# Performance work log

Hardware: AMD Instinct MI355X
Metric: run time of the kernel (lower is better)

Reference implementation:

```python
import jax, jax.numpy as jnp
from jax import lax
import numpy as np

D_MODEL = 1024
BATCH = 4
SEQ = 4096
DEPTH = 2

GRID_W = 64
CTX_LEN = 256
HEAD_DIM = 64
ROPE_BASE = 10000.0
EPS = 1e-6
NEG = -1e30
A_Q_HEADS = D_MODEL // (2 * HEAD_DIM)
A_KV_HEADS = 2
WINDOW = 128
BLOCK = 128
B_DV = 128
B_DK = 64
B_HEADS = D_MODEL // (2 * B_DV)
GATE_RANK = 16
GATE_TAU = 16.0
GLA_CHUNK = 64
C_HEADS = D_MODEL // HEAD_DIM
NA_ROWS = 8
NA_COLS = 16
NA_QCOLS = 16
NA_KCOLS = 32
D_FF = -(-8 * D_MODEL // (3 * 256)) * 256

A_Q = A_Q_HEADS * HEAD_DIM
A_KV = A_KV_HEADS * HEAD_DIM
B_QK = B_HEADS * B_DK
B_V = B_HEADS * B_DV
AB_SIZES = (A_Q, A_KV, A_KV, B_QK, B_QK, B_V, B_V, GATE_RANK, GATE_RANK)
AB_SPLITS = [int(s) for s in np.cumsum(AB_SIZES)[:-1]]
AB_IN = int(sum(AB_SIZES))
AB_OUT = A_Q + B_V
N_EVEN = (DEPTH + 1) // 2
N_ODD = DEPTH // 2


def rms_norm(x, g):
    xf = x.astype(jnp.float32)
    y = xf * lax.rsqrt(jnp.mean(xf * xf, axis=-1, keepdims=True) + EPS)
    return (y * g.astype(jnp.float32)).astype(x.dtype)


def to_heads(t, n):
    b, s, _ = t.shape
    return t.reshape(b, s, n, -1).transpose(0, 2, 1, 3)


def from_heads(t):
    b, n, s, d = t.shape
    return t.transpose(0, 2, 1, 3).reshape(b, s, n * d)


def axial_angles(T):
    nf = HEAD_DIM // 4
    inv = ROPE_BASE ** (-jnp.arange(nf, dtype=jnp.float32) / nf)
    t = jnp.arange(T)
    row = (t // GRID_W).astype(jnp.float32)
    col = (t % GRID_W).astype(jnp.float32)
    return row[:, None] * inv[None, :], col[:, None] * inv[None, :]


def rope_2d(t, ang_r, ang_c):
    half = t.shape[-1] // 2
    def rot(u, ang):
        u1, u2 = jnp.split(u, 2, axis=-1)
        cos = jnp.cos(ang).astype(u.dtype)
        sin = jnp.sin(ang).astype(u.dtype)
        return jnp.concatenate([u1 * cos - u2 * sin, u2 * cos + u1 * sin], axis=-1)
    return jnp.concatenate([rot(t[..., :half], ang_r), rot(t[..., half:], ang_c)], axis=-1)


def window_attention(q, k, v, qc, kc, vc, sink, need_ctx):
    b, hq, T, dh = q.shape
    hkv = k.shape[1]
    g = hq // hkv
    nb = T // BLOCK
    scale = dh ** -0.5
    qb = q.reshape(b, hkv, g, nb, BLOCK, dh)

    def band(t):
        tp = jnp.pad(t, ((0, 0), (0, 0), (BLOCK, BLOCK), (0, 0))).reshape(b, hkv, nb + 2, BLOCK, dh)
        return jnp.concatenate([tp[:, :, :-2], tp[:, :, 1:-1], tp[:, :, 2:]], axis=3)

    kb, vb = band(k), band(v)
    s_loc = jnp.einsum('bhgnqd,bhnkd->bhgnqk', qb, kb).astype(jnp.float32) * scale
    qpos = jnp.arange(nb)[:, None] * BLOCK + jnp.arange(BLOCK)[None, :]
    kpos = (jnp.arange(nb)[:, None] - 1) * BLOCK + jnp.arange(3 * BLOCK)[None, :]
    valid = ((jnp.abs(qpos[:, :, None] - kpos[:, None, :]) <= WINDOW)
             & (kpos >= 0)[:, None, :] & (kpos < T)[:, None, :])
    s_loc = jnp.where(valid, s_loc, NEG)
    s_ctx = jnp.einsum('bhgnqd,bhld->bhgnql', qb, kc).astype(jnp.float32) * scale
    sink_f = sink.astype(jnp.float32).reshape(1, hkv, g, 1, 1, 1)
    sink_l = jnp.broadcast_to(sink_f, s_loc.shape[:-1] + (1,))
    p = jax.nn.softmax(jnp.concatenate([s_loc, s_ctx, sink_l], axis=-1), axis=-1)
    nk = 3 * BLOCK
    L = kc.shape[2]
    o = (jnp.einsum('bhgnqk,bhnkd->bhgnqd', p[..., :nk].astype(v.dtype), vb)
         + jnp.einsum('bhgnql,bhld->bhgnqd', p[..., nk:nk + L].astype(v.dtype), vc))
    o = o.reshape(b, hq, T, dh)
    oc = None
    if need_ctx:
        qcb = qc.reshape(b, hkv, g, L, dh)
        sc = jnp.einsum('bhgqd,bhkd->bhgqk', qcb, kc).astype(jnp.float32) * scale
        sink_c = jnp.broadcast_to(sink.astype(jnp.float32).reshape(1, hkv, g, 1, 1), sc.shape[:-1] + (1,))
        pc = jax.nn.softmax(jnp.concatenate([sc, sink_c], axis=-1), axis=-1)
        oc = jnp.einsum('bhgqk,bhkd->bhgqd', pc[..., :L].astype(vc.dtype), vc).reshape(b, hq, L, dh)
    return o, oc


def gla_chunked(q, k, v, log_a, s0):
    b, h, T, dk = q.shape
    dv = v.shape[-1]
    n = T // GLA_CHUNK
    r = lambda t: t.reshape(b, h, n, GLA_CHUNK, t.shape[-1])
    q, k, v, la = r(q), r(k), r(v), r(log_a)
    cum = jnp.cumsum(la, axis=3)
    cum_last = cum[:, :, :, -1:, :]
    qg = q * jnp.exp(cum)
    kg = k * jnp.exp(-cum)
    kd = k * jnp.exp(cum_last - cum)
    causal = jnp.tril(jnp.ones((GLA_CHUNK, GLA_CHUNK), dtype=bool))
    att = jnp.where(causal, jnp.einsum('bhncd,bhnsd->bhncs', qg, kg), 0.0)
    o = jnp.einsum('bhncs,bhnsv->bhncv', att, v)
    ds = jnp.einsum('bhncd,bhncv->bhndv', kd, v)
    decay = jnp.exp(cum_last[:, :, :, 0, :])

    def step(s, inp):
        dcy, d = inp
        return dcy[..., None] * s + d, s

    s_fin, s_in = lax.scan(step, s0, (jnp.moveaxis(decay, 2, 0), jnp.moveaxis(ds, 2, 0)))
    s_in = jnp.moveaxis(s_in, 0, 2)
    o = o + jnp.einsum('bhncd,bhndv->bhncv', qg, s_in)
    return o.reshape(b, h, T, dv), s_fin


def gla_final_state(k, v, log_a):
    cum = jnp.cumsum(log_a, axis=2)
    kd = k * jnp.exp(cum[:, :, -1:, :] - cum)
    return jnp.einsum('bhtd,bhtv->bhdv', kd, v)


def bidir_gla(q, k, v, lf, lb, qc, kc, vc, lfc, lbc, need_ctx):
    flip = lambda t: t[:, :, ::-1]
    b, h, _, dk = q.shape
    dv = v.shape[-1]
    oc = None
    if need_ctx:
        zero = jnp.zeros((b, h, dk, dv), jnp.float32)
        oc_f, sc_f = gla_chunked(qc, kc, vc, lfc, zero)
        oc_b, sc_b = gla_chunked(flip(qc), flip(kc), flip(vc), flip(lbc), zero)
        oc = oc_f + flip(oc_b)
    else:
        sc_f = gla_final_state(kc, vc, lfc)
        sc_b = gla_final_state(flip(kc), flip(vc), flip(lbc))
    o_f, _ = gla_chunked(q, k, v, lf, sc_f)
    o_b, _ = gla_chunked(flip(q), flip(k), flip(v), flip(lb), sc_b)
    return o_f + flip(o_b), oc


def parallel_window_gla(hl, hc, w_in, w_out, sink, gf_w, gf_b, gb_w, gb_b, norm_g, ang_r, ang_c, need_ctx):
    def project(h):
        aq, ak, av, bq, bk, bv, bo, rf, rb = jnp.split(h @ w_in, AB_SPLITS, axis=-1)
        log_f = jax.nn.log_sigmoid((rf @ gf_w + gf_b).astype(jnp.float32)) / GATE_TAU
        log_b = jax.nn.log_sigmoid((rb @ gb_w + gb_b).astype(jnp.float32)) / GATE_TAU
        a = (to_heads(aq, A_Q_HEADS), to_heads(ak, A_KV_HEADS), to_heads(av, A_KV_HEADS))
        g = (to_heads(bq, B_HEADS).astype(jnp.float32) * B_DK ** -0.5,
             to_heads(bk, B_HEADS).astype(jnp.float32),
             to_heads(bv, B_HEADS).astype(jnp.float32),
             to_heads(log_f, B_HEADS), to_heads(log_b, B_HEADS))
        return a, g, bo

    (aq, ak, av), (bq, bk, bv, lf, lb), bo = project(hl)
    (aqc, akc, avc), (bqc, bkc, bvc, lfc, lbc), boc = project(hc)
    aq = rope_2d(aq, ang_r, ang_c)
    ak = rope_2d(ak, ang_r, ang_c)
    oa, oac = window_attention(aq, ak, av, aqc, akc, avc, sink, need_ctx)
    ob, obc = bidir_gla(bq, bk, bv, lf, lb, bqc, bkc, bvc, lfc, lbc, need_ctx)

    def gla_out(o, og):
        o = o * lax.rsqrt(jnp.mean(o * o, axis=-1, keepdims=True) + EPS)
        o = o * norm_g.astype(jnp.float32).reshape(B_HEADS, 1, B_DV)
        return from_heads(o).astype(og.dtype) * jax.nn.silu(og)

    yl = jnp.concatenate([from_heads(oa), gla_out(ob, bo)], axis=-1) @ w_out
    yc = None
    if need_ctx:
        yc = jnp.concatenate([from_heads(oac), gla_out(obc, boc)], axis=-1) @ w_out
    return yl, yc


def neighbourhood_attention(q, k, v, kc, vc, rel_bias):
    b, h, T, dh = q.shape
    rows = T // GRID_W
    kh = min(NA_ROWS, rows)
    scale = dh ** -0.5
    n_seg = GRID_W // NA_QCOLS
    kg = k.reshape(b, h, rows, GRID_W, dh)
    vg = v.reshape(b, h, rows, GRID_W, dh)
    qcol = np.arange(GRID_W).reshape(n_seg, NA_QCOLS)
    cs = np.clip(qcol - NA_COLS // 2, 0, GRID_W - NA_COLS)
    seg_start = np.clip(np.arange(n_seg) * NA_QCOLS - NA_COLS // 2, 0, GRID_W - NA_KCOLS)
    keycol = seg_start[:, None] + np.arange(NA_KCOLS)[None, :]
    col_ok = (keycol[:, None, :] >= cs[:, :, None]) & (keycol[:, None, :] < cs[:, :, None] + NA_COLS)
    col_off = np.clip(keycol[:, None, :] - qcol[:, :, None] + NA_COLS - 1, 0, 2 * NA_COLS - 2)
    bias_cols = rel_bias.astype(jnp.float32)[:, :, col_off]
    col_ok = jnp.asarray(col_ok)[:, :, None, :]

    def row_block(args):
        r, q_row = args
        rs = jnp.clip(r - kh // 2, 0, rows - kh)
        k_seg = lax.dynamic_slice_in_dim(kg, rs, kh, axis=2)[:, :, :, keycol]
        v_seg = lax.dynamic_slice_in_dim(vg, rs, kh, axis=2)[:, :, :, keycol]
        q_seg = q_row.reshape(b, h, n_seg, NA_QCOLS, dh)
        s = jnp.einsum('bhjqd,bhrjkd->bhjqrk', q_seg, k_seg).astype(jnp.float32) * scale
        row_off = rs + jnp.arange(kh) - r + NA_ROWS - 1
        bias = bias_cols[:, row_off].transpose(0, 2, 3, 1, 4)
        s = jnp.where(col_ok, s + bias[None], NEG)
        s_loc = s.reshape(b, h, n_seg, NA_QCOLS, kh * NA_KCOLS)
        s_ctx = jnp.einsum('bhjqd,bhld->bhjql', q_seg, kc).astype(jnp.float32) * scale
        p = jax.nn.softmax(jnp.concatenate([s_loc, s_ctx], axis=-1), axis=-1)
        nloc = kh * NA_KCOLS
        p_loc = p[..., :nloc].reshape(b, h, n_seg, NA_QCOLS, kh, NA_KCOLS).astype(v.dtype)
        o = (jnp.einsum('bhjqrk,bhrjkd->bhjqd', p_loc, v_seg)
             + jnp.einsum('bhjql,bhld->bhjqd', p[..., nloc:].astype(vc.dtype), vc))
        return o.reshape(b, h, GRID_W, dh)

    q_rows = jnp.moveaxis(q.reshape(b, h, rows, GRID_W, dh), 2, 0)
    out = lax.map(row_block, (jnp.arange(rows), q_rows))
    return jnp.moveaxis(out, 0, 2).reshape(b, h, T, dh)


def neighbourhood_mixer(hl, hc, w_in, w_out, rel_bias, need_ctx):
    q, k, v = [to_heads(t, C_HEADS) for t in jnp.split(hl @ w_in, 3, axis=-1)]
    qc, kc, vc = [to_heads(t, C_HEADS) for t in jnp.split(hc @ w_in, 3, axis=-1)]
    yl = from_heads(neighbourhood_attention(q, k, v, kc, vc, rel_bias)) @ w_out
    yc = None
    if need_ctx:
        sc = jnp.einsum('bhqd,bhkd->bhqk', qc, kc).astype(jnp.float32) * HEAD_DIM ** -0.5
        pc = jax.nn.softmax(sc, axis=-1).astype(vc.dtype)
        yc = from_heads(jnp.einsum('bhqk,bhkd->bhqd', pc, vc)) @ w_out
    return yl, yc
# ... rest of the reference not shown
```

## Files before the change

### kernel.hip

```cpp
#include <hip/hip_runtime.h>
#include <hip/hip_cooperative_groups.h>
#include <cstdio>
#include <cstdint>
namespace cg = cooperative_groups;
namespace pg8 {
#define PG8_LAS __attribute__((address_space(3)))
typedef unsigned short bf16_t;
typedef short bf16x8 __attribute__((ext_vector_type(8)));
typedef float f32x4 __attribute__((ext_vector_type(4)));
typedef unsigned u32x4 __attribute__((ext_vector_type(4)));
constexpr int BM = 256, BK = 64, HALF = 128, HTB = HALF * BK * 2  , STAGE_BYTES = 8 * HTB, NXCD = 8, WGM = 8;

__host__ __device__ __forceinline__ int lds_byte(int r, int c) { const int st = (r >> 4) * 2 + (c >> 5), rr = r & 15, cc = c & 31, ob = rr * 64 + cc * 2; return st * 1024 + (ob ^ (((ob >> 9) & 1) << 5)); }
__host__ __device__ __forceinline__ void stage_rc(int b, int& R, int& C) { const int st = b / 1024, sb = b % 1024, swz = sb ^ (((sb >> 9) & 1) << 5); R = (st >> 1) * 16 + swz / 64; C = (st & 1) * 32 + (swz % 64) / 2; }
__host__ __device__ __forceinline__ int perm32(int rho) { const int n = rho >> 4, i = rho & 15; return 8 * (i >> 2) + 4 * n + (i & 3); }

struct Unit { int pm, pn; };
struct Gemm { const bf16_t* A; const bf16_t* Bt; int M, N, K; };

struct StaticOrder {
    int nM, nN, nwg, G, c;
    __host__ __device__ void init(int M, int N, int G_, int c_) { nM = M / BM; nN = N / BM; nwg = nM * nN; G = G_; c = c_; }
    __host__ __device__ bool next(int i, Unit& u) const {
        const long L = (long)i * G + c; if (L >= nwg) return false;
        int wgid = (int)L; { const int q = nwg / NXCD, r = nwg % NXCD, xcd = wgid % NXCD, off = wgid / NXCD; wgid = (xcd < r ? xcd * (q + 1) : r * (q + 1) + (xcd - r) * q) + off; }
        const int nig = WGM * nN, gid = wgid / nig, fm = gid * WGM, gsz = (nM - fm) < WGM ? (nM - fm) : WGM;
        u.pm = fm + ((wgid % nig) % gsz); u.pn = (wgid % nig) / gsz; return true;
    }
    __device__ __forceinline__ void a_ready(const Unit&) const {}
    __device__ __forceinline__ void done(const Unit&) const {}
};

__device__ __forceinline__ unsigned cvt_pk_bf16(float lo, float hi) { unsigned r; asm volatile("v_cvt_pk_bf16_f32 %0, %1, %2" : "=v"(r) : "v"(lo), "v"(hi)); return r; }
template <class Epi, class Sched, bool ALIGN_EPI = false, bool SP2 = false>
__device__ __forceinline__ void gemm_phase(PG8_LAS unsigned char* lds, const Gemm g, const Sched& S, const Epi& E) {
    const int tid = threadIdx.x, wid = __builtin_amdgcn_readfirstlane(tid >> 6), lane = tid & 63, wr = wid >> 2, wc = wid & 3, fr = lane & 15, fq = lane >> 4;
    const int K = g.K, nt = K / BK;
    unsigned voffA[2], voffB[2];
#pragma unroll
    for (int i = 0; i < 2; ++i) { int R, C; stage_rc(tid * 16 + i * 8192, R, C); const int Rb = Epi::PERM ? ((R & ~31) + perm32(R & 31)) : R;
        voffA[i] = (unsigned)(R * K + C) * 2u; voffB[i] = (unsigned)(Rb * K + C) * 2u; }
    const size_t kstep = (size_t)(BK * 2);
    const size_t hstep = (size_t)HALF * K * 2;
    const size_t tstep = 2 * hstep;
    const unsigned ldsw = (unsigned)wid * 1024u;
    const int aoff = lds_byte(wr * 64 + fr, fq * 8), boff = lds_byte(wc * 32 + fr, fq * 8);
#define PG8_SA(b, h) (((b) * 2 + (h)) * HTB)
#define PG8_SB(b, h) ((4 + (b) * 2 + (h)) * HTB)
#define PG8_STAGE(bufoff, gbase, voff) do { _Pragma("unroll") for (int _i = 0; _i < 2; ++_i) \
        __builtin_amdgcn_global_load_lds((const unsigned*)((const char*)(gbase) + (voff)[_i]), (PG8_LAS unsigned*)(lds + (bufoff) + ldsw + _i * 8192), 16, 0, 0); } while (0)
#define PG8_LDA(dst, b, h) do { _Pragma("unroll") for (int m = 0; m < 4; ++m) _Pragma("unroll") for (int k = 0; k < 2; ++k) dst[m][k] = *(const PG8_LAS bf16x8*)(lds + PG8_SA(b, h) + aoff + m * 2048 + k * 1024); } while (0)
#define PG8_LDB(dst, b, h) do { _Pragma("unroll") for (int n = 0; n < 2; ++n) _Pragma("unroll") for (int k = 0; k < 2; ++k) dst[n][k] = *(const PG8_LAS bf16x8*)(lds + PG8_SB(b, h) + boff + n * 2048 + k * 1024); } while (0)
#define PG8_MMA(ai, bj, At, Bt) do { __builtin_amdgcn_s_setprio(1); _Pragma("unroll") for (int m = 0; m < 4; ++m) _Pragma("unroll") for (int n = 0; n < 2; ++n) _Pragma("unroll") for (int k = 0; k < 2; ++k) \
        acc[ai][bj][m][n] = __builtin_amdgcn_mfma_f32_16x16x32_bf16(Bt[n][k], At[m][k], acc[ai][bj][m][n], 0, 0, 0); __builtin_amdgcn_s_setprio(0); } while (0)
#define PG8_WAIT_V(n) asm volatile("s_waitcnt vmcnt(" #n ")" ::: "memory")
#define PG8_WAIT_L(n) asm volatile("s_waitcnt lgkmcnt(" #n ")" ::: "memory")
#define PG8_BAR __builtin_amdgcn_s_barrier()
#define PG8_SCHED __builtin_amdgcn_sched_barrier(0)
    Unit cur, nxt; int ui = 0;
    if (!S.next(0, cur)) return;
    f32x4 acc[2][2][4][2];
#pragma unroll
    for (int a = 0; a < 2; ++a)
#pragma unroll
        for (int b = 0; b < 2; ++b)
#pragma unroll
            for (int m = 0; m < 4; ++m)
#pragma unroll
                for (int n = 0; n < 2; ++n) acc[a][b][m][n] = (f32x4){0.f, 0.f, 0.f, 0.f};
    bf16x8 At[4][2], B0[2][2], B1[2][2];
// ... 141 lines not shown
            __builtin_amdgcn_fence(__ATOMIC_ACQUIRE, "agent");
            xb_add(&bar[XB_XGEN(b.x)], 1u);
            asm volatile("s_waitcnt vmcnt(0)" ::: "memory");
        } else {
            XB_SPIN(xb_ld(&bar[XB_XGEN(b.x)]) == gen, bar);
            __builtin_amdgcn_fence(__ATOMIC_ACQUIRE, "agent");
            asm volatile("s_waitcnt vmcnt(0)" ::: "memory");
        }
    }
    __syncthreads();
}

#define DI __device__ __forceinline__
#define LAS __attribute__((address_space(3)))
typedef unsigned short bf16;
typedef short bf16x8 __attribute__((ext_vector_type(8)));
typedef float f32x4 __attribute__((ext_vector_type(4)));
typedef unsigned u32x4 __attribute__((ext_vector_type(4)));
typedef unsigned u32x2 __attribute__((ext_vector_type(2)));

#ifndef COOP
#define COOP 1
#endif

constexpr int D = 1024, NBATCH = 4, SEQ = 4096, CTXL = 256, NLAT = NBATCH * SEQ, NCTX = NBATCH * CTXL, MT = NLAT + NCTX;
constexpr int FF = 2816, KEYS = SEQ + CTXL;
constexpr int LDP0 = 2560, LDP1 = 3072;
constexpr int C_AQ = 0, C_AK = 512, C_AV = 640, C_BQ = 768, C_BK = 1024, C_BV = 1280, C_BO = 1792, C_RF = 2304, C_RB = 2320;
constexpr float LOG2E = 1.4426950408889634f, EPS = 1e-6f;
constexpr int NCHUNK = 68;

constexpr size_t MiB = 1u << 20;
constexpr size_t WS_CTL = 0, WS_MOD = 1 * MiB, WS_XC = 2 * MiB, WS_WABI = 6 * MiB, WS_WABO = 11 * MiB, WS_WFI = 13 * MiB, WS_WFO = 35 * MiB, WS_WNI = 46 * MiB, WS_WNO = 52 * MiB;
constexpr size_t WS_HO = 54 * MiB, WS_YF = 88 * MiB, WS_P = 122 * MiB, WS_STC = 224 * MiB, WS_DEC = 228 * MiB, WS_END = 229 * MiB;
constexpr int LDS_BYTES = 147456;
constexpr int NWAVES = 8, NTHR = 512;

DI float bf2f(unsigned short h) { return __uint_as_float(((unsigned)h) << 16); }
DI unsigned pk2(float lo, float hi) { return pg8::cvt_pk_bf16(lo, hi); }
DI float wave_sum(float v) {
#pragma unroll
    for (int o = 1; o < 64; o <<= 1) v += __shfl_xor(v, o);
    return v;
}
DI float fast_exp2(float x) { return __builtin_amdgcn_exp2f(x); }
DI float silu_f(float g) { return g * __builtin_amdgcn_rcpf(1.0f + __expf(-g)); }
DI void unpack8(const bf16x8 v, float (&o)[8]) {
#pragma unroll
    for (int i = 0; i < 8; ++i) o[i] = bf2f((unsigned short)v[i]);
}
DI bf16x8 pack8(const float (&p)[8]) {
    u32x4 w; w.x = pk2(p[0], p[1]); w.y = pk2(p[2], p[3]); w.z = pk2(p[4], p[5]); w.w = pk2(p[6], p[7]);
    return __builtin_bit_cast(bf16x8, w);
}
#define MFMA16(a, b, c) __builtin_amdgcn_mfma_f32_16x16x32_bf16((a), (b), (c), 0, 0, 0)

struct EpiStore {
    static constexpr bool PERM = true, AFTER_DRAIN = false;
    bf16* O; int ldc;
    DI void operator()(const pg8::f32x4 (&acc)[2][2][4][2], const pg8::Unit& u, int wr, int wc, int fr, int fq) const {
        const int row0 = u.pm * 256 + wr * 64 + fr, col0 = u.pn * 256 + wc * 32 + 8 * fq;
#pragma unroll
        for (int ai = 0; ai < 2; ++ai)
#pragma unroll
            for (int m = 0; m < 4; ++m) { bf16* rowp = O + (size_t)(row0 + ai * 128 + m * 16) * ldc + col0;
#pragma unroll
                for (int bj = 0; bj < 2; ++bj) { const pg8::f32x4 v0 = acc[ai][bj][m][0], v1 = acc[ai][bj][m][1];
                    u32x4 w; w.x = pk2(v0[0], v0[1]); w.y = pk2(v0[2], v0[3]); w.z = pk2(v1[0], v1[1]); w.w = pk2(v1[2], v1[3]);
                    *(u32x4*)(rowp + bj * 128) = w; } }
    }
};
struct EpiSwiglu {
    static constexpr bool PERM = true, AFTER_DRAIN = false;
    bf16* O; int ldc;
    DI void operator()(const pg8::f32x4 (&acc)[2][2][4][2], const pg8::Unit& u, int wr, int wc, int fr, int fq) const {
        const int row0 = u.pm * 256 + wr * 64 + fr, col0 = u.pn * 128 + wc * 32 + 8 * fq;
#pragma unroll
        for (int ai = 0; ai < 2; ++ai)
#pragma unroll
            for (int m = 0; m < 4; ++m) { bf16* rowp = O + (size_t)(row0 + ai * 128 + m * 16) * ldc + col0;
                const pg8::f32x4 g0 = acc[ai][0][m][0], g1 = acc[ai][0][m][1], u0 = acc[ai][1][m][0], u1 = acc[ai][1][m][1];
                u32x4 w; w.x = pk2(silu_f(g0[0]) * u0[0], silu_f(g0[1]) * u0[1]); w.y = pk2(silu_f(g0[2]) * u0[2], silu_f(g0[3]) * u0[3]);
                w.z = pk2(silu_f(g1[0]) * u1[0], silu_f(g1[1]) * u1[1]); w.w = pk2(silu_f(g1[2]) * u1[2], silu_f(g1[3]) * u1[3]);
                *(u32x4*)rowp = w; }
    }
};

struct Args { const float* in[23]; float* out; unsigned char* ws; int ph_lo, ph_hi; };
enum { I_X = 0, I_C, I_CTX, I_CCTX, I_WMOD, I_BMOD, I_GMPRE, I_GMPOST, I_GFPRE, I_GFPOST, I_WFI, I_WFO, I_ABWI, I_ABWO, I_SINK, I_GFW, I_GFB, I_GBW, I_GBB, I_GNORM, I_NAWI, I_NAWO, I_RELB };

DI void transpose_item(const float* W, int K, int N, bf16* WT, int k0, int n0, int drow0, LAS float* scr, int lane) {
#pragma unroll 8
    for (int i = 0; i < 32; ++i) { const int kk = 2 * i + (lane >> 5); scr[kk * 33 + (lane & 31)] = W[(size_t)(k0 + kk) * N + n0 + (lane & 31)]; }
    asm volatile("s_waitcnt lgkmcnt(0)" ::: "memory");
    const int c = lane & 7;
#pragma unroll
    for (int j = 0; j < 4; ++j) { const int n = (lane >> 3) + 8 * j; const LAS float* s = scr + (8 * c) * 33 + n;
        u32x4 o; o.x = pk2(s[0 * 33], s[1 * 33]); o.y = pk2(s[2 * 33], s[3 * 33]); o.z = pk2(s[4 * 33], s[5 * 33]); o.w = pk2(s[6 * 33], s[7 * 33]);
        *(u32x4*)(WT + (size_t)(drow0 + n) * K + k0 + 8 * c) = o; }
    asm volatile("s_waitcnt lgkmcnt(0)" ::: "memory");
}
DI void xpose_plain(const float* W, int K, int N, bf16* WT, int item, LAS float* scr, int lane) {
    const int nblk = N / 32, kb = item / nblk, nb = item % nblk;
    transpose_item(W, K, N, WT, 64 * kb, 32 * nb, 32 * nb, scr, lane);
}
DI void xpose_ffnin(const float* W, bf16* WT, int item, LAS float* scr, int lane) {
    const int nblk = 5632 / 32, kb = item / nblk, nb = item % nblk, n0 = 32 * nb;
    const int bj = n0 >= FF ? 1 : 0, cc = n0 - bj * FF, drow0 = 256 * (cc >> 7) + 128 * bj + (cc & 127);
    transpose_item(W, 1024, 5632, WT, 64 * kb, n0, drow0, scr, lane);
}

DI void phase_prologue(const Args& a, LAS unsigned char* lds, int tid, int lane, int wave) {
    unsigned char* ws = a.ws;
    {
        LAS float* sl = (LAS float*)lds;
        LAS float* red = (LAS float*)(lds + 32768);
        for (int i = tid; i < 5 * 1024; i += NTHR) { const int s = i >> 10, k = i & 1023; const float v = s < 4 ? a.in[I_C][s * 1024 + k] : a.in[I_CCTX][k]; sl[i] = v / (1.0f + __expf(-v)); }
        __syncthreads();
// ... 7 lines not shown
#pragma unroll
                for (int s = 0; s < 5; ++s) acc[s] += sl[s * 1024 + kb + k] * w; }
#pragma unroll
            for (int s = 0; s < 5; ++s) red[(wave * 5 + s) * 64 + lane] = acc[s];
            __syncthreads();
            if (tid < 320) { const int s = tid >> 6, l = tid & 63; float t = 0.f;
#pragma unroll
                for (int w = 0; w < 8; ++w) t += red[(w * 5 + s) * 64 + l];
                const int c2 = (u % 96) * 64 + l;
                ((float*)(ws + WS_MOD))[(size_t)(layer * 5 + s) * 6144 + c2] = t + a.in[I_BMOD][layer * 6144 + c2]; }
            __syncthreads();
        }
        __syncthreads();
    }
    LAS float* scr = (LAS float*)(lds + wave * 16384);
    const int gw = blockIdx.x * NWAVES + wave, NGW = gridDim.x * NWAVES;
    constexpr int I_1 = 16 * 73, I_2 = 16 * 32, I_3 = 16 * 176, I_4 = 44 * 32, I_5 = 16 * 96, I_6 = 16 * 32;
    constexpr int NITEMS = I_1 + I_2 + 2 * I_3 + 2 * I_4 + I_5 + I_6;
    for (int it = gw; it < NITEMS; it += NGW) {
        int r = it;
        if (r < I_1) { xpose_plain(a.in[I_ABWI], 1024, 2336, (bf16*)(ws + WS_WABI), r, scr, lane); continue; } r -= I_1;
        if (r < I_2) { xpose_plain(a.in[I_ABWO], 1024, 1024, (bf16*)(ws + WS_WABO), r, scr, lane); continue; } r -= I_2;
        if (r < I_3) { xpose_ffnin(a.in[I_WFI], (bf16*)(ws + WS_WFI), r, scr, lane); continue; } r -= I_3;
        if (r < I_3) { xpose_ffnin(a.in[I_WFI] + (size_t)1024 * 5632, (bf16*)(ws + WS_WFI) + (size_t)5632 * 1024, r, scr, lane); continue; } r -= I_3;
        if (r < I_4) { xpose_plain(a.in[I_WFO], FF, 1024, (bf16*)(ws + WS_WFO), r, scr, lane); continue; } r -= I_4;
        if (r < I_4) { xpose_plain(a.in[I_WFO] + (size_t)FF * 1024, FF, 1024, (bf16*)(ws + WS_WFO) + (size_t)1024 * FF, r, scr, lane); continue; } r -= I_4;
        if (r < I_5) { xpose_plain(a.in[I_NAWI], 1024, 3072, (bf16*)(ws + WS_WNI), r, scr, lane); continue; } r -= I_5;
        xpose_plain(a.in[I_NAWO], 1024, 1024, (bf16*)(ws + WS_WNO), r, scr, lane);
    }
    { u32x4* z = (u32x4*)((bf16*)(ws + WS_WABI) + (size_t)2336 * 1024); const u32x4 zero = {0u, 0u, 0u, 0u};
      for (int i = blockIdx.x * NTHR + tid; i < 224 * 128; i += gridDim.x * NTHR) z[i] = zero; }
}

DI void row_op(const float* xsrc, const bf16* y, const float* gpost, const float* gate, float* xdst,
               const float* gpre, const float* shift, const float* scale, bf16* hdst, int lane) {
    f32x4 v[4];
#pragma unroll
    for (int j = 0; j < 4; ++j) v[j] = *((const f32x4*)xsrc + lane + 64 * j);
    if (y) {
        f32x4 yv[4]; float s = 0.f;
#pragma unroll
        for (int j = 0; j < 4; ++j) { const u32x2 w = *((const u32x2*)y + lane + 64 * j);
            yv[j] = (f32x4){__uint_as_float(w.x << 16), __uint_as_float(w.x & 0xffff0000u), __uint_as_float(w.y << 16), __uint_as_float(w.y & 0xffff0000u)};
            s += (yv[j].x * yv[j].x + yv[j].y * yv[j].y) + (yv[j].z * yv[j].z + yv[j].w * yv[j].w); }
        const float rstd = __builtin_amdgcn_rsqf(wave_sum(s) * (1.0f / D) + EPS);
#pragma unroll
        for (int j = 0; j < 4; ++j) { const f32x4 gp = *((const f32x4*)gpost + lane + 64 * j), gt = *((const f32x4*)gate + lane + 64 * j);
            v[j] = v[j] + gt * (yv[j] * rstd * gp); }
    }
    if (xdst) {
#pragma unroll
        for (int j = 0; j < 4; ++j) *((f32x4*)xdst + lane + 64 * j) = v[j];
    }
    if (hdst) {
        float s = 0.f;
#pragma unroll
        for (int j = 0; j < 4; ++j) s += (v[j].x * v[j].x + v[j].y * v[j].y) + (v[j].z * v[j].z + v[j].w * v[j].w);
        const float rstd = __builtin_amdgcn_rsqf(wave_sum(s) * (1.0f / D) + EPS);
#pragma unroll
        for (int j = 0; j < 4; ++j) { const f32x4 gp = *((const f32x4*)gpre + lane + 64 * j), sh = *((const f32x4*)shift + lane + 64 * j), sc = *((const f32x4*)scale + lane + 64 * j);
            const f32x4 h = v[j] * rstd * gp * (sc + 1.0f) + sh;
            u32x2 w; w.x = pk2(h.x, h.y); w.y = pk2(h.z, h.w);
            *((u32x2*)hdst + lane + 64 * j) = w; }
    }
}
DI void phase_rows(const Args& a, int mode, int layer, int lane, int wave) {
    unsigned char* ws = a.ws;
    const float* MOD = (const float*)(ws + WS_MOD);
    bf16* H = (bf16*)(ws + WS_HO); const bf16* YF = (const bf16*)(ws + WS_YF); float* XC = (float*)(ws + WS_XC);
    const int gw = blockIdx.x * NWAVES + wave, NGW = gridDim.x * NWAVES;
    const int nrows = (layer == 0) ? MT : NLAT;
    for (int m = gw; m < nrows; m += NGW) {
        const bool lat = m < NLAT; const int s = lat ? (m >> 12) : 4;
        const float* mod = MOD + (size_t)(layer * 5 + s) * 6144;
        float* xcur = lat ? a.out + (size_t)m * D : XC + (size_t)(m - NLAT) * D;
        if (mode == 0) {
            const float* xin = lat ? a.in[I_X] + (size_t)m * D : a.in[I_CTX] + (size_t)(m - NLAT) * D;
            row_op(xin, nullptr, nullptr, nullptr, nullptr, a.in[I_GMPRE], mod, mod + 1024, H + (size_t)m * D, lane);
        } else if (mode == 1) {
            const float* xin = (layer == 0) ? (lat ? a.in[I_X] + (size_t)m * D : a.in[I_CTX] + (size_t)(m - NLAT) * D) : xcur;
            row_op(xin, YF + (size_t)m * D, a.in[I_GMPOST] + layer * D, mod + 2048, xcur, a.in[I_GFPRE] + layer * D, mod + 3072, mod + 4096, H + (size_t)m * D, lane);
        } else {
            if (layer == 0) { const float* mod1 = MOD + (size_t)(5 + s) * 6144;
                row_op(xcur, YF + (size_t)m * D, a.in[I_GFPOST], mod + 5120, xcur, a.in[I_GMPRE] + D, mod1, mod1 + 1024, H + (size_t)m * D, lane); }
            else row_op(xcur, YF + (size_t)m * D, a.in[I_GFPOST] + D, mod + 5120, xcur, nullptr, nullptr, nullptr, nullptr, lane);
        }
    }
}

DI float xmax_quads(float x) {
    unsigned u = __float_as_uint(x);
    auto r = __builtin_amdgcn_permlane16_swap(u, u, false, false);
    u = __float_as_uint(fmaxf(__uint_as_float(r[0]), __uint_as_float(r[1])));
    auto r2 = __builtin_amdgcn_permlane32_swap(u, u, false, false);
    return fmaxf(__uint_as_float(r2[0]), __uint_as_float(r2[1]));
}
DI float xsum_quads(float x) {
    unsigned u = __float_as_uint(x);
    auto r = __builtin_amdgcn_permlane16_swap(u, u, false, false);
    u = __float_as_uint(__uint_as_float(r[0]) + __uint_as_float(r[1]));
    auto r2 = __builtin_amdgcn_permlane32_swap(u, u, false, false);
    return __uint_as_float(r2[0]) + __uint_as_float(r2[1]);
}
struct KVFrag { bf16x8 kf[2][2]; bf16x8 vf[4]; };
DI void kv_load(KVFrag& f, const bf16* kp, int kld, const bf16* vp, int vld, int fr, int fq) {
#pragma unroll
    for (int h = 0; h < 2; ++h)
#pragma unroll
        for (int ks = 0; ks < 2; ++ks) f.kf[h][ks] = *(const bf16x8*)(kp + (size_t)((fr >> 2) * 8 + h * 4 + (fr & 3)) * kld + ks * 32 + fq * 8);
#pragma unroll
    for (int nt = 0; nt < 4; ++nt) f.vf[nt] = *(const bf16x8*)(vp + (size_t)(nt * 16 + fr) * vld + fq * 8);
}
template <int MODE>
DI void attn_one(f32x4 (&o)[4], float& mrun, float& lrun, const bf16x8 (&qf)[2], const KVFrag& f, float sc2, int d0, unsigned okmask, const float (&bias)[8]) {
    f32x4 s0 = {0.f, 0.f, 0.f, 0.f}, s1 = {0.f, 0.f, 0.f, 0.f};
    s0 = MFMA16(f.kf[0][0], qf[0], s0); s0 = MFMA16(f.kf[0][1], qf[1], s0);
    s1 = MFMA16(f.kf[1][0], qf[0], s1); s1 = MFMA16(f.kf[1][1], qf[1], s1);
    float sv[8] = {s0[0], s0[1], s0[2], s0[3], s1[0], s1[1], s1[2], s1[3]};
// ... 305 lines not shown
    const int prow_pos = t >> 6, pcol_pos = t & 63;
#pragma unroll
    for (int i = 0; i < 5; ++i) { const int pi = lane + 64 * i, head = pi >> 5, rem = pi & 31, half = rem >> 4, j = rem & 15;
        const int c1 = head * 64 + half * 32 + j, pos = half ? pcol_pos : prow_pos;
        const float cs = ROPE_COS[pos * 16 + j], sn = ROPE_SIN[pos * 16 + j];
        const float u1 = bf2f(prow[c1]), u2 = bf2f(prow[c1 + 16]);
        prow[c1] = (unsigned short)(pk2(u1 * cs - u2 * sn, 0.f) & 0xffffu); prow[c1 + 16] = (unsigned short)(pk2(u2 * cs + u1 * sn, 0.f) & 0xffffu); }
}

constexpr int NPHASE = 19;
#ifndef NA_NR
#define NA_NR 2
#endif
#ifndef PROBE_MASK
#define PROBE_MASK 0u
#endif
#define REPS(k) (((PROBE_MASK >> (k)) & 1u) ? 2 : 1)
__global__ void __launch_bounds__(NTHR, 2) fwd_kernel(Args a) {
    extern __shared__ __attribute__((aligned(16))) unsigned char lds_raw[];
    LAS unsigned char* lds = (LAS unsigned char*)lds_raw;
    const int tid = threadIdx.x, lane = tid & 63, wave = __builtin_amdgcn_readfirstlane(tid >> 6);
    const int G = gridDim.x, gw = blockIdx.x * NWAVES + wave, NGW = G * NWAVES;
    unsigned char* ws = a.ws;
    const int lo = a.ph_lo, hi = a.ph_hi;
#define IN(k) (lo <= (k) && (k) < hi)
#ifndef PROBE_SYNC
#define PROBE_SYNC 1
#endif
    volatile LAS unsigned* MISC = (volatile LAS unsigned*)(lds + 131072 + 320);
    if (tid < 32) MISC[tid] = 0u;
    __syncthreads();
    unsigned* barw = (unsigned*)(ws + WS_CTL);
    XcdBarrier xbar; xbar.bar = barw; xbar.x = 0; xbar.st = MISC + 8;
#define SEAM(k) do { if (IN(k) && IN((k) + 1)) { for (int sr_ = 0; sr_ < PROBE_SYNC; ++sr_) { if ((k) == 0) { cg::this_grid().sync(); if (sr_ == 0) xbar = xcd_barrier_post(barw, MISC + 8); } else xcd_barrier(xbar); } } } while (0)
    bf16* H = (bf16*)(ws + WS_HO); bf16* YF = (bf16*)(ws + WS_YF); bf16* P = (bf16*)(ws + WS_P);

    if (IN(0)) { if (blockIdx.x == 0) { for (int i = tid; i < XCD_BAR_WORDS; i += NTHR) barw[i] = 0u; }
        for (int rep = 0; rep < REPS(0); ++rep) { phase_prologue(a, lds, tid, lane, wave); __syncthreads(); } } SEAM(0);
    if (IN(1)) { for (int rep = 0; rep < REPS(1); ++rep) phase_rows(a, 0, 0, lane, wave); } SEAM(1);
    if (IN(2)) { pg8::Gemm g{H, (const bf16*)(ws + WS_WABI), MT, LDP0, D}; pg8::StaticOrder S; S.init(MT, LDP0, G, (int)blockIdx.x);
        EpiStore E{P, LDP0}; pg8::gemm_phase<EpiStore, pg8::StaticOrder, true, true>(lds, g, S, E); if (REPS(2) > 1) { pg8::gemm_phase<EpiStore, pg8::StaticOrder, true, true>(lds, g, S, E); } } SEAM(2);
    if (IN(3)) {
        for (int rep = 0; rep < REPS(3); ++rep) for (int u = blockIdx.x; u < 32 * NCHUNK; u += G) gla_g1_unit(a, lds, u, tid, lane, wave);
        __syncthreads();
        for (int m = gw; m < NLAT; m += NGW) rope_row(P + (size_t)m * LDP0, m & 4095, lane);
        for (int u = gw; u < NBATCH * 2 * 68; u += NGW) vt_unit(P, LDP0, C_AV, 2, YF, u, lds + wave * 16384, lane);
    } SEAM(3);
    if (IN(4)) {
        for (int rep = 0; rep < REPS(4); ++rep) for (int wt = gw; wt < 2176; wt += NGW) window_attn_tile(a, wt, lane);
        gla_scan(a, tid);
    } SEAM(4);
    if (IN(5)) { for (int rep = 0; rep < REPS(5); ++rep) for (int u = blockIdx.x; u < 16 * NCHUNK; u += G) gla_g3_unit(a, lds, u, tid, lane, wave); } SEAM(5);
    if (IN(6)) { pg8::Gemm g{H, (const bf16*)(ws + WS_WABO), MT, D, D}; pg8::StaticOrder S; S.init(MT, D, G, (int)blockIdx.x);
        EpiStore E{YF, D}; pg8::gemm_phase<EpiStore, pg8::StaticOrder, true, true>(lds, g, S, E); if (REPS(6) > 1) { pg8::gemm_phase<EpiStore, pg8::StaticOrder, true, true>(lds, g, S, E); } } SEAM(6);
    if (IN(7)) { for (int rep = 0; rep < REPS(7); ++rep) phase_rows(a, 1, 0, lane, wave); } SEAM(7);
    if (IN(8)) { pg8::Gemm g{H, (const bf16*)(ws + WS_WFI), MT, 2 * FF, D}; pg8::StaticOrder S; S.init(MT, 2 * FF, G, (int)blockIdx.x);
        EpiSwiglu E{P, FF}; pg8::gemm_phase<EpiSwiglu, pg8::StaticOrder, true, true>(lds, g, S, E); if (REPS(8) > 1) { pg8::gemm_phase<EpiSwiglu, pg8::StaticOrder, true, true>(lds, g, S, E); } } SEAM(8);
    if (IN(9)) { pg8::Gemm g{P, (const bf16*)(ws + WS_WFO), MT, D, FF}; pg8::StaticOrder S; S.init(MT, D, G, (int)blockIdx.x);
        EpiStore E{YF, D}; pg8::gemm_phase<EpiStore, pg8::StaticOrder, true, true>(lds, g, S, E); if (REPS(9) > 1) { pg8::gemm_phase<EpiStore, pg8::StaticOrder, true, true>(lds, g, S, E); } } SEAM(9);
    if (IN(10)) { phase_rows(a, 2, 0, lane, wave); } SEAM(10);
    if (IN(11)) { pg8::Gemm g{H, (const bf16*)(ws + WS_WNI), MT, LDP1, D}; pg8::StaticOrder S; S.init(MT, LDP1, G, (int)blockIdx.x);
        EpiStore E{P, LDP1}; pg8::gemm_phase<EpiStore, pg8::StaticOrder, true, true>(lds, g, S, E); if (REPS(11) > 1) { pg8::gemm_phase<EpiStore, pg8::StaticOrder, true, true>(lds, g, S, E); } } SEAM(11);
    if (IN(12)) { for (int rep = 0; rep < REPS(12); ++rep) for (int u = gw; u < NBATCH * 16 * 68; u += NGW) vt_unit(P, LDP1, 2048, 16, YF, u, lds + wave * 16384, lane); } SEAM(12);
    if (IN(13)) { for (int rep = 0; rep < REPS(13); ++rep) for (int gid = gw; gid < 16384 / NA_NR; gid += NGW) na_attn_group<NA_NR>(a, gid, lane, (LAS float*)(lds + wave * 16384)); } SEAM(13);
    if (IN(14)) { pg8::Gemm g{H, (const bf16*)(ws + WS_WNO), NLAT, D, D}; pg8::StaticOrder S; S.init(NLAT, D, G, (int)blockIdx.x);
        EpiStore E{YF, D}; pg8::gemm_phase<EpiStore, pg8::StaticOrder, true, true>(lds, g, S, E); if (REPS(14) > 1) { pg8::gemm_phase<EpiStore, pg8::StaticOrder, true, true>(lds, g, S, E); } } SEAM(14);
    if (IN(15)) { phase_rows(a, 1, 1, lane, wave); } SEAM(15);
    if (IN(16)) { pg8::Gemm g{H, (const bf16*)(ws + WS_WFI) + (size_t)5632 * 1024, NLAT, 2 * FF, D}; pg8::StaticOrder S; S.init(NLAT, 2 * FF, G, (int)blockIdx.x);
        EpiSwiglu E{P, FF}; pg8::gemm_phase<EpiSwiglu, pg8::StaticOrder, true, true>(lds, g, S, E); if (REPS(16) > 1) { pg8::gemm_phase<EpiSwiglu, pg8::StaticOrder, true, true>(lds, g, S, E); } } SEAM(16);
    if (IN(17)) { pg8::Gemm g{P, (const bf16*)(ws + WS_WFO) + (size_t)1024 * FF, NLAT, D, FF}; pg8::StaticOrder S; S.init(NLAT, D, G, (int)blockIdx.x);
        EpiStore E{YF, D}; pg8::gemm_phase<EpiStore, pg8::StaticOrder, true, true>(lds, g, S, E); if (REPS(17) > 1) { pg8::gemm_phase<EpiStore, pg8::StaticOrder, true, true>(lds, g, S, E); } } SEAM(17);
    if (IN(18)) { phase_rows(a, 2, 1, lane, wave); }
#undef IN
#undef SEAM
}

extern "C" void kernel_launch(void* const* d_in, const int* in_sizes, int n_in, void* d_out, int out_size, void* d_ws, size_t ws_size, hipStream_t stream) {
    static int grid = 0;
    if (grid == 0) {
        if (n_in != 23 || out_size != NLAT * D || ws_size < WS_END) { fprintf(stderr, "kernel_launch: unexpected problem shape (n_in %d, out %d, ws %zu)\n", n_in, out_size, ws_size); grid = -1; return; }
        int dev = 0, cus = 0, per_cu = 0;
        (void)hipGetDevice(&dev); (void)hipDeviceGetAttribute(&cus, hipDeviceAttributeMultiprocessorCount, dev);
        if (hipFuncSetAttribute((const void*)fwd_kernel, hipFuncAttributeMaxDynamicSharedMemorySize, LDS_BYTES) != hipSuccess) { fprintf(stderr, "kernel_launch: hipFuncSetAttribute failed\n"); grid = -1; return; }
        (void)hipOccupancyMaxActiveBlocksPerMultiprocessor(&per_cu, (const void*)fwd_kernel, NTHR, LDS_BYTES);
        if (per_cu < 1) per_cu = 1;
        (void)hipGetLastError();
        grid = cus * per_cu;
    }
    if (grid < 0) return;
    Args a{};
    for (int i = 0; i < 23; ++i) a.in[i] = (const float*)d_in[i];
    a.out = (float*)d_out; a.ws = (unsigned char*)d_ws;
#if COOP
    a.ph_lo = 0; a.ph_hi = NPHASE;
    void* args[] = {&a};
    hipError_t e = hipLaunchCooperativeKernel((const void*)fwd_kernel, dim3(grid), dim3(NTHR), args, LDS_BYTES, stream);
    if (e != hipSuccess) fprintf(stderr, "cooperative launch failed: %s (grid %d)\n", hipGetErrorString(e), grid);
#else
    for (int p = 0; p < NPHASE; ++p) { a.ph_lo = p; a.ph_hi = p + 1; hipLaunchKernelGGL(fwd_kernel, dim3(grid), dim3(NTHR), LDS_BYTES, stream, a); }
#endif
}
```

Measured before the change: 1.505 ms.

## Split-K the context-row output GEMMs across idle blocks and sum partials in row ops

```diff
diff --git a/kernel.hip b/kernel.hip
--- a/kernel.hip
+++ b/kernel.hip
@@ -16,7 +16,7 @@
 __host__ __device__ __forceinline__ int perm32(int rho) { const int n = rho >> 4, i = rho & 15; return 8 * (i >> 2) + 4 * n + (i & 3); }
 
 struct Unit { int pm, pn; };
-struct Gemm { const bf16_t* A; const bf16_t* Bt; int M, N, K; };
+struct Gemm { const bf16_t* A; const bf16_t* Bt; int M, N, K, Kext; };
 
 struct StaticOrder {
     int nM, nN, nwg, G, c;
@@ -35,7 +35,7 @@
 template <class Epi, class Sched, bool ALIGN_EPI = false, bool SP2 = false>
 __device__ __forceinline__ void gemm_phase(PG8_LAS unsigned char* lds, const Gemm g, const Sched& S, const Epi& E) {
     const int tid = threadIdx.x, wid = __builtin_amdgcn_readfirstlane(tid >> 6), lane = tid & 63, wr = wid >> 2, wc = wid & 3, fr = lane & 15, fq = lane >> 4;
-    const int K = g.K, nt = K / BK;
+    const int K = g.K, nt = g.Kext / BK;
     unsigned voffA[2], voffB[2];
 #pragma unroll
     for (int i = 0; i < 2; ++i) { int R, C; stage_rc(tid * 16 + i * 8192, R, C); const int Rb = Epi::PERM ? ((R & ~31) + perm32(R & 31)) : R;
@@ -243,7 +243,8 @@
 
 constexpr size_t MiB = 1u << 20;
 constexpr size_t WS_CTL = 0, WS_MOD = 1 * MiB, WS_XC = 2 * MiB, WS_WABI = 6 * MiB, WS_WABO = 11 * MiB, WS_WFI = 13 * MiB, WS_WFO = 35 * MiB, WS_WNI = 46 * MiB, WS_WNO = 52 * MiB;
-constexpr size_t WS_HO = 54 * MiB, WS_YF = 88 * MiB, WS_P = 122 * MiB, WS_STC = 224 * MiB, WS_DEC = 228 * MiB, WS_END = 229 * MiB;
+constexpr size_t WS_HO = 54 * MiB, WS_YF = 88 * MiB, WS_P = 122 * MiB, WS_STC = 224 * MiB, WS_DEC = 228 * MiB, WS_END = 246 * MiB;
+constexpr size_t WS_PART = 224 * MiB;
 constexpr int LDS_BYTES = 147456;
 constexpr int NWAVES = 8, NTHR = 512;
 
@@ -295,6 +296,13 @@
                 w.z = pk2(silu_f(g1[0]) * u1[0], silu_f(g1[1]) * u1[1]); w.w = pk2(silu_f(g1[2]) * u1[2], silu_f(g1[3]) * u1[3]);
                 *(u32x4*)rowp = w; }
     }
+};
+
+struct OneUnit {
+    int pm, pn; bool has;
+    DI bool next(int i, pg8::Unit& u) const { if (i != 0 || !has) return false; u.pm = pm; u.pn = pn; return true; }
+    DI void a_ready(const pg8::Unit&) const {}
+    DI void done(const pg8::Unit&) const {}
 };
 
 struct Args { const float* in[23]; float* out; unsigned char* ws; int ph_lo, ph_hi; };
@@ -368,7 +376,7 @@
       for (int i = blockIdx.x * NTHR + tid; i < 224 * 128; i += gridDim.x * NTHR) z[i] = zero; }
 }
 
-DI void row_op(const float* xsrc, const bf16* y, const float* gpost, const float* gate, float* xdst,
+DI void row_op(const float* xsrc, const bf16* y, int nslice, const float* gpost, const float* gate, float* xdst,
                const float* gpre, const float* shift, const float* scale, bf16* hdst, int lane) {
     f32x4 v[4];
 #pragma unroll
@@ -376,9 +384,13 @@
     if (y) {
         f32x4 yv[4]; float s = 0.f;
 #pragma unroll
-        for (int j = 0; j < 4; ++j) { const u32x2 w = *((const u32x2*)y + lane + 64 * j);
-            yv[j] = (f32x4){__uint_as_float(w.x << 16), __uint_as_float(w.x & 0xffff0000u), __uint_as_float(w.y << 16), __uint_as_float(w.y & 0xffff0000u)};
-            s += (yv[j].x * yv[j].x + yv[j].y * yv[j].y) + (yv[j].z * yv[j].z + yv[j].w * yv[j].w); }
+        for (int j = 0; j < 4; ++j) yv[j] = (f32x4){0.f, 0.f, 0.f, 0.f};
+        for (int sl = 0; sl < nslice; ++sl) {
+#pragma unroll
+            for (int j = 0; j < 4; ++j) { const u32x2 w = *((const u32x2*)(y + (size_t)sl * NCTX * D) + lane + 64 * j);
+                yv[j] = yv[j] + (f32x4){__uint_as_float(w.x << 16), __uint_as_float(w.x & 0xffff0000u), __uint_as_float(w.y << 16), __uint_as_float(w.y & 0xffff0000u)}; } }
+#pragma unroll
+        for (int j = 0; j < 4; ++j) s += (yv[j].x * yv[j].x + yv[j].y * yv[j].y) + (yv[j].z * yv[j].z + yv[j].w * yv[j].w);
         const float rstd = __builtin_amdgcn_rsqf(wave_sum(s) * (1.0f / D) + EPS);
 #pragma unroll
         for (int j = 0; j < 4; ++j) { const f32x4 gp = *((const f32x4*)gpost + lane + 64 * j), gt = *((const f32x4*)gate + lane + 64 * j);
@@ -403,7 +415,7 @@
 DI void phase_rows(const Args& a, int mode, int layer, int lane, int wave) {
     unsigned char* ws = a.ws;
     const float* MOD = (const float*)(ws + WS_MOD);
-    bf16* H = (bf16*)(ws + WS_HO); const bf16* YF = (const bf16*)(ws + WS_YF); float* XC = (float*)(ws + WS_XC);
+    bf16* H = (bf16*)(ws + WS_HO); const bf16* YF = (const bf16*)(ws + WS_YF); const bf16* PART = (const bf16*)(ws + WS_PART); float* XC = (float*)(ws + WS_XC);
     const int gw = blockIdx.x * NWAVES + wave, NGW = gridDim.x * NWAVES;
     const int nrows = (layer == 0) ? MT : NLAT;
     for (int m = gw; m < nrows; m += NGW) {
@@ -412,14 +424,14 @@
         float* xcur = lat ? a.out + (size_t)m * D : XC + (size_t)(m - NLAT) * D;
         if (mode == 0) {
             const float* xin = lat ? a.in[I_X] + (size_t)m * D : a.in[I_CTX] + (size_t)(m - NLAT) * D;
-            row_op(xin, nullptr, nullptr, nullptr, nullptr, a.in[I_GMPRE], mod, mod + 1024, H + (size_t)m * D, lane);
+            row_op(xin, nullptr, 0, nullptr, nullptr, nullptr, a.in[I_GMPRE], mod, mod + 1024, H + (size_t)m * D, lane);
         } else if (mode == 1) {
             const float* xin = (layer == 0) ? (lat ? a.in[I_X] + (size_t)m * D : a.in[I_CTX] + (size_t)(m - NLAT) * D) : xcur;
-            row_op(xin, YF + (size_t)m * D, a.in[I_GMPOST] + layer * D, mod + 2048, xcur, a.in[I_GFPRE] + layer * D, mod + 3072, mod + 4096, H + (size_t)m * D, lane);
+            row_op(xin, (layer == 0 && !lat) ? PART + (size_t)(m - NLAT) * D : YF + (size_t)m * D, (layer == 0 && !lat) ? 4 : 1, a.in[I_GMPOST] + layer * D, mod + 2048, xcur, a.in[I_GFPRE] + layer * D, mod + 3072, mod + 4096, H + (size_t)m * D, lane);
         } else {
             if (layer == 0) { const float* mod1 = MOD + (size_t)(5 + s) * 6144;
-                row_op(xcur, YF + (size_t)m * D, a.in[I_GFPOST], mod + 5120, xcur, a.in[I_GMPRE] + D, mod1, mod1 + 1024, H + (size_t)m * D, lane); }
-            else row_op(xcur, YF + (size_t)m * D, a.in[I_GFPOST] + D, mod + 5120, xcur, nullptr, nullptr, nullptr, nullptr, lane);
+                row_op(xcur, lat ? YF + (size_t)m * D : PART + (size_t)(m - NLAT) * D, lat ? 1 : 11, a.in[I_GFPOST], mod + 5120, xcur, a.in[I_GMPRE] + D, mod1, mod1 + 1024, H + (size_t)m * D, lane); }
+            else row_op(xcur, YF + (size_t)m * D, 1, a.in[I_GFPOST] + D, mod + 5120, xcur, nullptr, nullptr, nullptr, nullptr, lane);
         }
     }
 }
@@ -791,13 +803,17 @@
     __syncthreads();
     unsigned* barw = (unsigned*)(ws + WS_CTL);
     XcdBarrier xbar; xbar.bar = barw; xbar.x = 0; xbar.st = MISC + 8;
-#define SEAM(k) do { if (IN(k) && IN((k) + 1)) { for (int sr_ = 0; sr_ < PROBE_SYNC; ++sr_) { if ((k) == 0) { cg::this_grid().sync(); if (sr_ == 0) xbar = xcd_barrier_post(barw, MISC + 8); } else xcd_barrier(xbar); } } } while (0)
+    if (hi - lo > 1) {
+        if (blockIdx.x == 0) { for (int i = tid; i < XCD_BAR_WORDS; i += NTHR) barw[i] = 0u; }
+        cg::this_grid().sync();
+        xbar = xcd_barrier_post(barw, MISC + 8);
+    }
+#define SEAM(k) do { if (IN(k) && IN((k) + 1)) { for (int sr_ = 0; sr_ < PROBE_SYNC; ++sr_) xcd_barrier(xbar); } } while (0)
     bf16* H = (bf16*)(ws + WS_HO); bf16* YF = (bf16*)(ws + WS_YF); bf16* P = (bf16*)(ws + WS_P);
 
-    if (IN(0)) { if (blockIdx.x == 0) { for (int i = tid; i < XCD_BAR_WORDS; i += NTHR) barw[i] = 0u; }
-        for (int rep = 0; rep < REPS(0); ++rep) { phase_prologue(a, lds, tid, lane, wave); __syncthreads(); } } SEAM(0);
+    if (IN(0)) { for (int rep = 0; rep < REPS(0); ++rep) { phase_prologue(a, lds, tid, lane, wave); __syncthreads(); } } SEAM(0);
     if (IN(1)) { for (int rep = 0; rep < REPS(1); ++rep) phase_rows(a, 0, 0, lane, wave); } SEAM(1);
-    if (IN(2)) { pg8::Gemm g{H, (const bf16*)(ws + WS_WABI), MT, LDP0, D}; pg8::StaticOrder S; S.init(MT, LDP0, G, (int)blockIdx.x);
+    if (IN(2)) { pg8::Gemm g{H, (const bf16*)(ws + WS_WABI), MT, LDP0, D, D}; pg8::StaticOrder S; S.init(MT, LDP0, G, (int)blockIdx.x);
         EpiStore E{P, LDP0}; pg8::gemm_phase<EpiStore, pg8::StaticOrder, true, true>(lds, g, S, E); if (REPS(2) > 1) { pg8::gemm_phase<EpiStore, pg8::StaticOrder, true, true>(lds, g, S, E); } } SEAM(2);
     if (IN(3)) {
         for (int rep = 0; rep < REPS(3); ++rep) for (int u = blockIdx.x; u < 32 * NCHUNK; u += G) gla_g1_unit(a, lds, u, tid, lane, wave);
@@ -810,24 +826,30 @@
         gla_scan(a, tid);
     } SEAM(4);
     if (IN(5)) { for (int rep = 0; rep < REPS(5); ++rep) for (int u = blockIdx.x; u < 16 * NCHUNK; u += G) gla_g3_unit(a, lds, u, tid, lane, wave); } SEAM(5);
-    if (IN(6)) { pg8::Gemm g{H, (const bf16*)(ws + WS_WABO), MT, D, D}; pg8::StaticOrder S; S.init(MT, D, G, (int)blockIdx.x);
-        EpiStore E{YF, D}; pg8::gemm_phase<EpiStore, pg8::StaticOrder, true, true>(lds, g, S, E); if (REPS(6) > 1) { pg8::gemm_phase<EpiStore, pg8::StaticOrder, true, true>(lds, g, S, E); } } SEAM(6);
+    if (IN(6)) { pg8::Gemm g{H, (const bf16*)(ws + WS_WABO), NLAT, D, D, D}; pg8::StaticOrder S; S.init(NLAT, D, G, (int)blockIdx.x);
+        EpiStore E{YF, D}; pg8::gemm_phase<EpiStore, pg8::StaticOrder, true, true>(lds, g, S, E); if (REPS(6) > 1) { pg8::gemm_phase<EpiStore, pg8::StaticOrder, true, true>(lds, g, S, E); }
+        { const int bx = (int)blockIdx.x, kc = bx >> 4, uu = bx & 15; OneUnit S1{uu >> 2, uu & 3, bx < 64};
+          pg8::Gemm g1{H + (size_t)NLAT * D + kc * 256, (const bf16*)(ws + WS_WABO) + kc * 256, NCTX, D, D, 256};
+          EpiStore E1{(bf16*)(ws + WS_PART) + (size_t)kc * NCTX * D, D}; pg8::gemm_phase<EpiStore, OneUnit, true, true>(lds, g1, S1, E1); } } SEAM(6);
     if (IN(7)) { for (int rep = 0; rep < REPS(7); ++rep) phase_rows(a, 1, 0, lane, wave); } SEAM(7);
-    if (IN(8)) { pg8::Gemm g{H, (const bf16*)(ws + WS_WFI), MT, 2 * FF, D}; pg8::StaticOrder S; S.init(MT, 2 * FF, G, (int)blockIdx.x);
+    if (IN(8)) { pg8::Gemm g{H, (const bf16*)(ws + WS_WFI), MT, 2 * FF, D, D}; pg8::StaticOrder S; S.init(MT, 2 * FF, G, (int)blockIdx.x);
         EpiSwiglu E{P, FF}; pg8::gemm_phase<EpiSwiglu, pg8::StaticOrder, true, true>(lds, g, S, E); if (REPS(8) > 1) { pg8::gemm_phase<EpiSwiglu, pg8::StaticOrder, true, true>(lds, g, S, E); } } SEAM(8);
-    if (IN(9)) { pg8::Gemm g{P, (const bf16*)(ws + WS_WFO), MT, D, FF}; pg8::StaticOrder S; S.init(MT, D, G, (int)blockIdx.x);
-        EpiStore E{YF, D}; pg8::gemm_phase<EpiStore, pg8::StaticOrder, true, true>(lds, g, S, E); if (REPS(9) > 1) { pg8::gemm_phase<EpiStore, pg8::StaticOrder, true, true>(lds, g, S, E); } } SEAM(9);
+    if (IN(9)) { pg8::Gemm g{P, (const bf16*)(ws + WS_WFO), NLAT, D, FF, FF}; pg8::StaticOrder S; S.init(NLAT, D, G, (int)blockIdx.x);
+        EpiStore E{YF, D}; pg8::gemm_phase<EpiStore, pg8::StaticOrder, true, true>(lds, g, S, E); if (REPS(9) > 1) { pg8::gemm_phase<EpiStore, pg8::StaticOrder, true, true>(lds, g, S, E); }
+        { const int bx = (int)blockIdx.x, kc = bx >> 4, uu = bx & 15; OneUnit S1{uu >> 2, uu & 3, bx < 176};
+          pg8::Gemm g1{P + (size_t)NLAT * FF + kc * 256, (const bf16*)(ws + WS_WFO) + kc * 256, NCTX, D, FF, 256};
+          EpiStore E1{(bf16*)(ws + WS_PART) + (size_t)kc * NCTX * D, D}; pg8::gemm_phase<EpiStore, OneUnit, true, true>(lds, g1, S1, E1); } } SEAM(9);
     if (IN(10)) { phase_rows(a, 2, 0, lane, wave); } SEAM(10);
-    if (IN(11)) { pg8::Gemm g{H, (const bf16*)(ws + WS_WNI), MT, LDP1, D}; pg8::StaticOrder S; S.init(MT, LDP1, G, (int)blockIdx.x);
+    if (IN(11)) { pg8::Gemm g{H, (const bf16*)(ws + WS_WNI), MT, LDP1, D, D}; pg8::StaticOrder S; S.init(MT, LDP1, G, (int)blockIdx.x);
         EpiStore E{P, LDP1}; pg8::gemm_phase<EpiStore, pg8::StaticOrder, true, true>(lds, g, S, E); if (REPS(11) > 1) { pg8::gemm_phase<EpiStore, pg8::StaticOrder, true, true>(lds, g, S, E); } } SEAM(11);
     if (IN(12)) { for (int rep = 0; rep < REPS(12); ++rep) for (int u = gw; u < NBATCH * 16 * 68; u += NGW) vt_unit(P, LDP1, 2048, 16, YF, u, lds + wave * 16384, lane); } SEAM(12);
     if (IN(13)) { for (int rep = 0; rep < REPS(13); ++rep) for (int gid = gw; gid < 16384 / NA_NR; gid += NGW) na_attn_group<NA_NR>(a, gid, lane, (LAS float*)(lds + wave * 16384)); } SEAM(13);
-    if (IN(14)) { pg8::Gemm g{H, (const bf16*)(ws + WS_WNO), NLAT, D, D}; pg8::StaticOrder S; S.init(NLAT, D, G, (int)blockIdx.x);
+    if (IN(14)) { pg8::Gemm g{H, (const bf16*)(ws + WS_WNO), NLAT, D, D, D}; pg8::StaticOrder S; S.init(NLAT, D, G, (int)blockIdx.x);
         EpiStore E{YF, D}; pg8::gemm_phase<EpiStore, pg8::StaticOrder, true, true>(lds, g, S, E); if (REPS(14) > 1) { pg8::gemm_phase<EpiStore, pg8::StaticOrder, true, true>(lds, g, S, E); } } SEAM(14);
     if (IN(15)) { phase_rows(a, 1, 1, lane, wave); } SEAM(15);
-    if (IN(16)) { pg8::Gemm g{H, (const bf16*)(ws + WS_WFI) + (size_t)5632 * 1024, NLAT, 2 * FF, D}; pg8::StaticOrder S; S.init(NLAT, 2 * FF, G, (int)blockIdx.x);
+    if (IN(16)) { pg8::Gemm g{H, (const bf16*)(ws + WS_WFI) + (size_t)5632 * 1024, NLAT, 2 * FF, D, D}; pg8::StaticOrder S; S.init(NLAT, 2 * FF, G, (int)blockIdx.x);
         EpiSwiglu E{P, FF}; pg8::gemm_phase<EpiSwiglu, pg8::StaticOrder, true, true>(lds, g, S, E); if (REPS(16) > 1) { pg8::gemm_phase<EpiSwiglu, pg8::StaticOrder, true, true>(lds, g, S, E); } } SEAM(16);
-    if (IN(17)) { pg8::Gemm g{P, (const bf16*)(ws + WS_WFO) + (size_t)1024 * FF, NLAT, D, FF}; pg8::StaticOrder S; S.init(NLAT, D, G, (int)blockIdx.x);
+    if (IN(17)) { pg8::Gemm g{P, (const bf16*)(ws + WS_WFO) + (size_t)1024 * FF, NLAT, D, FF, FF}; pg8::StaticOrder S; S.init(NLAT, D, G, (int)blockIdx.x);
         EpiStore E{YF, D}; pg8::gemm_phase<EpiStore, pg8::StaticOrder, true, true>(lds, g, S, E); if (REPS(17) > 1) { pg8::gemm_phase<EpiStore, pg8::StaticOrder, true, true>(lds, g, S, E); } } SEAM(17);
     if (IN(18)) { phase_rows(a, 2, 1, lane, wave); }
 #undef IN
```

After: 1.480 ms. No clear change (-1.7%).
